# Kernel optimization log

Hardware: AMD Instinct MI355X
Metric: run time of the kernel (lower is better)

Reference implementation:

```python
"""Hybrid YOCO-style decoder trunk: chunked causal gMLP spatial-gating layer(s) first, then sliding-window GQA layer(s) with attention sinks that all read one shared K/V.

Inputs: x (BATCH, SEQ, D_MODEL) float32 plus per-layer parameters (see setup_inputs).
Output: (BATCH, SEQ, D_MODEL).
"""
import jax, jax.numpy as jnp
from jax import lax

D_MODEL = 1024
BATCH = 4
SEQ = 4096
DEPTH = 2

N_A_LAYERS = DEPTH // 2
N_B_LAYERS = DEPTH - N_A_LAYERS
CHUNK = 128
A_EXPAND = 2
A_WIDTH = A_EXPAND * D_MODEL
A_GROUPS = 16
A_GROUP_DIM = A_WIDTH // A_GROUPS
HEAD_DIM = 64
N_Q_HEADS = D_MODEL // HEAD_DIM
N_KV_HEADS = max(1, N_Q_HEADS // 8)
Q_PER_KV = N_Q_HEADS // N_KV_HEADS
B_WIDTH = N_Q_HEADS * HEAD_DIM
KV_WIDTH = N_KV_HEADS * HEAD_DIM
WINDOW = 128
ROPE_THETA = 10000.0
EPS = 1e-5


def rms_norm(x, g):
    xf = x.astype(jnp.float32)
    y = xf * lax.rsqrt(jnp.mean(xf * xf, axis=-1, keepdims=True) + EPS) * g.astype(jnp.float32)
    return y.astype(x.dtype)


def layer_norm(x, g, b):
    xf = x.astype(jnp.float32)
    mu = jnp.mean(xf, axis=-1, keepdims=True)
    xc = xf - mu
    var = jnp.mean(xc * xc, axis=-1, keepdims=True)
    y = xc * lax.rsqrt(var + EPS) * g.astype(jnp.float32) + b.astype(jnp.float32)
    return y.astype(x.dtype)


def rotary(x, pos):
    dh = x.shape[-1]
    inv_freq = ROPE_THETA ** (-jnp.arange(0, dh, 2, dtype=jnp.float32) / dh)
    ang = pos[:, None] * inv_freq[None, :]
    cos = jnp.cos(ang)[None, :, None, :].astype(x.dtype)
    sin = jnp.sin(ang)[None, :, None, :].astype(x.dtype)
    x1, x2 = jnp.split(x, 2, axis=-1)
    return jnp.concatenate([x1 * cos - x2 * sin, x2 * cos + x1 * sin], axis=-1)


def band(t):
    b, s, h, d = t.shape
    blk = t.reshape(b, s // CHUNK, CHUNK, h, d)
    prev = jnp.concatenate([jnp.zeros_like(blk[:, :1]), blk[:, :-1]], axis=1)
    return jnp.concatenate([prev, blk], axis=2)


def gmlp_mixer(h, w_in, ln_g, ln_b, ws, bs, w_out):
    b, s, _ = h.shape
    nc = s // CHUNK
    z = h @ w_in
    u, v, g = jnp.split(z, 3, axis=-1)
    v = layer_norm(v, ln_g, ln_b)
    v = v.reshape(b, nc, CHUNK, A_GROUPS, A_GROUP_DIM)
    causal = jnp.tril(jnp.ones((CHUNK, CHUNK), dtype=bool))
    wsm = jnp.where(causal[None], ws, jnp.zeros_like(ws)).astype(v.dtype)
    sv = jnp.einsum('gts,bcsgd->bctgd', wsm, v) + bs.T[:, :, None].astype(v.dtype)
    sv = sv.reshape(b, s, A_WIDTH)
    y = u * sv * jax.nn.silu(g)
    return y @ w_out


def swa_mixer(h, k_band, v_band, pos, w_in, b_q, sinks, w_out):
    b, s, _ = h.shape
    nb = s // CHUNK
    z = h @ w_in
    q, g = jnp.split(z, 2, axis=-1)
    q = (q + b_q).reshape(b, s, N_Q_HEADS, HEAD_DIM)
    q = rotary(q, pos).reshape(b, nb, CHUNK, N_KV_HEADS, Q_PER_KV, HEAD_DIM)
    scores = jnp.einsum('bnqhrd,bnkhd->bnhrqk', q, k_band).astype(jnp.float32) * (HEAD_DIM ** -0.5)
    qi = jnp.arange(CHUNK)[:, None]
    kj = jnp.arange(2 * CHUNK)[None, :]
    rel = kj - CHUNK - qi
    in_window = (rel <= 0) & (rel > -WINDOW)
    key_valid = (jnp.arange(nb)[:, None] * CHUNK + jnp.arange(2 * CHUNK)[None, :] - CHUNK) >= 0
    mask = in_window[None] & key_valid[:, None, :]
    scores = jnp.where(mask[None, :, None, None], scores, -jnp.inf)
    sink = sinks.astype(jnp.float32).reshape(N_KV_HEADS, Q_PER_KV)[None, None, :, :, None, None]
    m = jnp.maximum(jnp.max(scores, axis=-1, keepdims=True), sink)
    p = jnp.exp(scores - m)
    denom = jnp.sum(p, axis=-1, keepdims=True) + jnp.exp(sink - m)
    p = (p / denom).astype(v_band.dtype)
    o = jnp.einsum('bnhrqk,bnkhd->bnqhrd', p, v_band).reshape(b, s, B_WIDTH)
    y = o * jax.nn.silu(g)
    return y @ w_out


def setup_inputs(seed: int = 0) -> dict:
    key = jax.random.key(seed)
    ks = jax.random.split(key, 20)
    f32 = jnp.float32
    nrm = lambda k, shp, sc: jax.random.normal(k, shp, f32) * sc
    return {
        "x": nrm(ks[0], (BATCH, SEQ, D_MODEL), 1.0),
        "a_norm_g": 1.0 + nrm(ks[1], (N_A_LAYERS, D_MODEL), 0.02),
        "a_w_in": nrm(ks[2], (N_A_LAYERS, D_MODEL, 3 * A_WIDTH), D_MODEL ** -0.5),
        "a_ln_g": 1.0 + nrm(ks[3], (N_A_LAYERS, A_WIDTH), 0.02),
        "a_ln_b": nrm(ks[4], (N_A_LAYERS, A_WIDTH), 0.02),
        "a_ws": nrm(ks[5], (N_A_LAYERS, A_GROUPS, CHUNK, CHUNK), 0.5 * CHUNK ** -0.5),
        "a_bs": 1.0 + nrm(ks[6], (N_A_LAYERS, A_GROUPS, CHUNK), 0.02),
        "a_w_out": nrm(ks[7], (N_A_LAYERS, A_WIDTH, D_MODEL), 0.5 * A_WIDTH ** -0.5),
        "kv_norm_g": 1.0 + nrm(ks[8], (D_MODEL,), 0.02),
        "w_kv": nrm(ks[9], (D_MODEL, 2 * KV_WIDTH), D_MODEL ** -0.5),
        "b_kv": nrm(ks[10], (2 * KV_WIDTH,), 0.02),
        "b_norm_g": 1.0 + nrm(ks[11], (N_B_LAYERS, D_MODEL), 0.02),
        "b_w_in": nrm(ks[12], (N_B_LAYERS, D_MODEL, 2 * B_WIDTH), D_MODEL ** -0.5),
        "b_bq": nrm(ks[13], (N_B_LAYERS, B_WIDTH), 0.02),
        "b_sinks": nrm(ks[14], (N_B_LAYERS, N_Q_HEADS), 1.0),
        "b_w_out": nrm(ks[15], (N_B_LAYERS, B_WIDTH, D_MODEL), B_WIDTH ** -0.5),
        "final_norm_g": 1.0 + nrm(ks[16], (D_MODEL,), 0.02),
    }


def reference(x, a_norm_g, a_w_in, a_ln_g, a_ln_b, a_ws, a_bs, a_w_out, kv_norm_g, w_kv, b_kv,
              b_norm_g, b_w_in, b_bq, b_sinks, b_w_out, final_norm_g):
    b, s, _ = x.shape
    pos = jnp.arange(s, dtype=jnp.float32)
    h = x
    k_band = None
    v_band = None
    for l in range(DEPTH):
        if l < N_A_LAYERS:
            i = l
            h = h + gmlp_mixer(rms_norm(h, a_norm_g[i]), a_w_in[i], a_ln_g[i], a_ln_b[i],
                               a_ws[i], a_bs[i], a_w_out[i])
        else:
            if l == N_A_LAYERS:
                kv = rms_norm(h, kv_norm_g) @ w_kv + b_kv
                k, v = jnp.split(kv, 2, axis=-1)
                k = rotary(k.reshape(b, s, N_KV_HEADS, HEAD_DIM), pos)
                v = v.reshape(b, s, N_KV_HEADS, HEAD_DIM)
                k_band = band(k)
                v_band = band(v)
            i = l - N_A_LAYERS
            h = h + swa_mixer(rms_norm(h, b_norm_g[i]), k_band, v_band, pos,
                              b_w_in[i], b_bq[i], b_sinks[i], b_w_out[i])
    return rms_norm(h, final_norm_g)
```

## Files before the change

### kernel.hip

```cpp
#include <hip/hip_runtime.h>
#include <hip/hip_cooperative_groups.h>
#include <cstdio>
#include <cstdint>
#include <cmath>
namespace cg = cooperative_groups;
namespace pg8 {
#define PG8_LAS __attribute__((address_space(3)))
typedef unsigned short bf16_t;
typedef short bf16x8 __attribute__((ext_vector_type(8)));
typedef float f32x4 __attribute__((ext_vector_type(4)));
typedef unsigned u32x4 __attribute__((ext_vector_type(4)));
constexpr int BM = 256, BK = 64, HALF = 128, HTB = HALF * BK * 2  , STAGE_BYTES = 8 * HTB, NXCD = 8, WGM = 8;

__host__ __device__ __forceinline__ int lds_byte(int r, int c) { const int st = (r >> 4) * 2 + (c >> 5), rr = r & 15, cc = c & 31, ob = rr * 64 + cc * 2; return st * 1024 + (ob ^ (((ob >> 9) & 1) << 5)); }
__host__ __device__ __forceinline__ void stage_rc(int b, int& R, int& C) { const int st = b / 1024, sb = b % 1024, swz = sb ^ (((sb >> 9) & 1) << 5); R = (st >> 1) * 16 + swz / 64; C = (st & 1) * 32 + (swz % 64) / 2; }
__host__ __device__ __forceinline__ int perm32(int rho) { const int n = rho >> 4, i = rho & 15; return 8 * (i >> 2) + 4 * n + (i & 3); }

struct Unit { int pm, pn; };
struct Gemm { const bf16_t* A; const bf16_t* Bt; int M, N, K; };

struct StaticOrder {
    int nM, nN, nwg, G, c;
    __host__ __device__ void init(int M, int N, int G_, int c_) { nM = M / BM; nN = N / BM; nwg = nM * nN; G = G_; c = c_; }
    __host__ __device__ bool next(int i, Unit& u) const {
// ... 130 lines not shown
    const size_t tstep = 2 * hstep;
    const unsigned ldsw = (unsigned)wid * 1024u;
    const int aoff = lds_byte(wr * 64 + fr, fq * 8), boff = lds_byte(wc * 32 + fr, fq * 8);
#define PG8_SA(b, h) (((b) * 2 + (h)) * HTB)
#define PG8_SB(b, h) ((4 + (b) * 2 + (h)) * HTB)
#define PG8_STAGE(bufoff, gbase, voff) do { _Pragma("unroll") for (int _i = 0; _i < 2; ++_i) \
        __builtin_amdgcn_global_load_lds((const unsigned*)((const char*)(gbase) + (voff)[_i]), (PG8_LAS unsigned*)(lds + (bufoff) + ldsw + _i * 8192), 16, 0, 0); } while (0)
#define PG8_LDA(dst, b, h) do { _Pragma("unroll") for (int m = 0; m < 4; ++m) _Pragma("unroll") for (int k = 0; k < 2; ++k) dst[m][k] = *(const PG8_LAS bf16x8*)(lds + PG8_SA(b, h) + aoff + m * 2048 + k * 1024); } while (0)
#define PG8_LDB(dst, b, h) do { _Pragma("unroll") for (int n = 0; n < 2; ++n) _Pragma("unroll") for (int k = 0; k < 2; ++k) dst[n][k] = *(const PG8_LAS bf16x8*)(lds + PG8_SB(b, h) + boff + n * 2048 + k * 1024); } while (0)
#define PG8_MMA(ai, bj, At, Bt) do { __builtin_amdgcn_s_setprio(1); _Pragma("unroll") for (int m = 0; m < 4; ++m) _Pragma("unroll") for (int n = 0; n < 2; ++n) _Pragma("unroll") for (int k = 0; k < 2; ++k) \
        acc[ai][bj][m][n] = __builtin_amdgcn_mfma_f32_16x16x32_bf16(Bt[n][k], At[m][k], acc[ai][bj][m][n], 0, 0, 0); __builtin_amdgcn_s_setprio(0); } while (0)
#define PG8_WAIT_V(n) asm volatile("s_waitcnt vmcnt(" #n ")" ::: "memory")
#define PG8_WAIT_L(n) asm volatile("s_waitcnt lgkmcnt(" #n ")" ::: "memory")
#define PG8_BAR __builtin_amdgcn_s_barrier()
#define PG8_SCHED __builtin_amdgcn_sched_barrier(0)
    Unit cur, nxt; int ui = 0;
    if (!S.next(0, cur)) return;
    f32x4 acc[2][2][4][2];
#pragma unroll
    for (int a = 0; a < 2; ++a)
#pragma unroll
        for (int b = 0; b < 2; ++b)
#pragma unroll
            for (int m = 0; m < 4; ++m)
#pragma unroll
                for (int n = 0; n < 2; ++n) acc[a][b][m][n] = (f32x4){0.f, 0.f, 0.f, 0.f};
    bf16x8 At[4][2], B0[2][2], B1[2][2];
    const char* cA = (const char*)g.A + (size_t)cur.pm * tstep; const char* cB = (const char*)g.Bt + (size_t)cur.pn * tstep;
    S.a_ready(cur);
    if constexpr (SP2) {
        PG8_STAGE(PG8_SB(0, 0), cB, voffB); PG8_STAGE(PG8_SB(0, 1), cB + hstep, voffB); PG8_STAGE(PG8_SA(0, 0), cA, voffA); PG8_STAGE(PG8_SA(0, 1), cA + hstep, voffA);
        if (wr == 1) PG8_BAR;
        PG8_WAIT_V(2); PG8_BAR;
        PG8_STAGE(PG8_SB(1, 0), cB + kstep, voffB); PG8_STAGE(PG8_SA(1, 0), cA + kstep, voffA); PG8_STAGE(PG8_SB(1, 1), cB + hstep + kstep, voffB);
        PG8_WAIT_V(6); PG8_BAR;
    } else {
        PG8_STAGE(PG8_SB(0, 0), cB, voffB); PG8_STAGE(PG8_SA(0, 0), cA, voffA); PG8_STAGE(PG8_SB(0, 1), cB + hstep, voffB); PG8_STAGE(PG8_SA(0, 1), cA + hstep, voffA);
        if (wr == 1) PG8_BAR;
        PG8_WAIT_V(4); PG8_BAR;
        PG8_STAGE(PG8_SB(1, 0), cB + kstep, voffB); PG8_STAGE(PG8_SA(1, 0), cA + kstep, voffA); PG8_STAGE(PG8_SB(1, 1), cB + hstep + kstep, voffB);
        PG8_WAIT_V(6); PG8_BAR;
    }
    for (;;) {
        const bool has_next = S.next(ui + 1, nxt);
        const char* nA = has_next ? (const char*)g.A + (size_t)nxt.pm * tstep : cA; const char* nB = has_next ? (const char*)g.Bt + (size_t)nxt.pn * tstep : cB;
        for (int t = 0; t < nt; t += 2) {
            const bool last = (t == nt - 2);
            const char* a1 = cA + (size_t)(t + 1) * kstep;
            const char* a2 = last ? nA : cA + (size_t)(t + 2) * kstep; const char* b2 = last ? nB : cB + (size_t)(t + 2) * kstep;
            const char* a3 = a2 + kstep; const char* b3 = b2 + kstep;
            if (last && has_next) S.a_ready(nxt);
            if constexpr (SP2) {
            PG8_LDB(B0, 0, 0); PG8_LDB(B1, 0, 1); PG8_SCHED; PG8_LDA(At, 0, 0); PG8_STAGE(PG8_SA(1, 1), a1 + hstep, voffA);
            PG8_WAIT_V(8); PG8_WAIT_L(0); PG8_BAR; PG8_MMA(0, 0, At, B0); PG8_MMA(0, 1, At, B1); PG8_BAR; PG8_SCHED;
            PG8_LDA(At, 0, 1); PG8_STAGE(PG8_SB(0, 0), b2, voffB); PG8_STAGE(PG8_SB(0, 1), b2 + hstep, voffB); PG8_STAGE(PG8_SA(0, 0), a2, voffA);
            PG8_WAIT_V(8); PG8_WAIT_L(0); PG8_BAR; PG8_MMA(1, 0, At, B0); PG8_MMA(1, 1, At, B1); PG8_BAR; PG8_SCHED;
            PG8_LDB(B0, 1, 0); PG8_LDB(B1, 1, 1); PG8_SCHED; PG8_LDA(At, 1, 0); PG8_STAGE(PG8_SA(0, 1), a2 + hstep, voffA);
            PG8_WAIT_V(8); PG8_WAIT_L(0); PG8_BAR; PG8_MMA(0, 0, At, B0); PG8_MMA(0, 1, At, B1); PG8_BAR; PG8_SCHED;
            PG8_LDA(At, 1, 1); PG8_STAGE(PG8_SB(1, 0), b3, voffB); PG8_STAGE(PG8_SB(1, 1), b3 + hstep, voffB); PG8_STAGE(PG8_SA(1, 0), a3, voffA);
            PG8_WAIT_V(8); PG8_WAIT_L(0); PG8_BAR; PG8_MMA(1, 0, At, B0); PG8_MMA(1, 1, At, B1); PG8_BAR; PG8_SCHED;
            } else {
            PG8_LDB(B0, 0, 0); PG8_SCHED; PG8_LDA(At, 0, 0); PG8_STAGE(PG8_SA(1, 1), a1 + hstep, voffA);
            PG8_WAIT_L(8); PG8_BAR; PG8_WAIT_L(0); PG8_MMA(0, 0, At, B0); PG8_BAR; PG8_SCHED;
            PG8_LDB(B1, 0, 1); PG8_STAGE(PG8_SB(0, 0), b2, voffB);
            PG8_BAR; PG8_WAIT_L(0); PG8_MMA(0, 1, At, B1); PG8_BAR;
            PG8_LDA(At, 0, 1); PG8_STAGE(PG8_SA(0, 0), a2, voffA);
            PG8_BAR; PG8_WAIT_L(0); PG8_MMA(1, 0, At, B0); PG8_BAR; PG8_SCHED;
            PG8_STAGE(PG8_SB(0, 1), b2 + hstep, voffB);
            PG8_WAIT_V(6); PG8_BAR; PG8_MMA(1, 1, At, B1); PG8_BAR;
            PG8_LDB(B0, 1, 0); PG8_SCHED; PG8_LDA(At, 1, 0); PG8_STAGE(PG8_SA(0, 1), a2 + hstep, voffA);
            PG8_WAIT_L(8); PG8_BAR; PG8_WAIT_L(0); PG8_MMA(0, 0, At, B0); PG8_BAR; PG8_SCHED;
            PG8_LDB(B1, 1, 1); PG8_STAGE(PG8_SB(1, 0), b3, voffB);
            PG8_BAR; PG8_WAIT_L(0); PG8_MMA(0, 1, At, B1); PG8_BAR;
            PG8_LDA(At, 1, 1); PG8_STAGE(PG8_SA(1, 0), a3, voffA);
            PG8_BAR; PG8_WAIT_L(0); PG8_MMA(1, 0, At, B0); PG8_BAR; PG8_SCHED;
            PG8_STAGE(PG8_SB(1, 1), b3 + hstep, voffB);
            PG8_WAIT_V(6); PG8_BAR; PG8_MMA(1, 1, At, B1); PG8_BAR;
            }
        }
        if constexpr (ALIGN_EPI) { if (wr == 0) PG8_BAR; }
        if constexpr (!Epi::AFTER_DRAIN) { E(acc, cur, wr, wc, fr, fq); S.done(cur); }
        if (!has_next) break;
#pragma unroll
        for (int a = 0; a < 2; ++a)
#pragma unroll
            for (int b = 0; b < 2; ++b)
#pragma unroll
                for (int m = 0; m < 4; ++m)
#pragma unroll
                    for (int n = 0; n < 2; ++n) acc[a][b][m][n] = (f32x4){0.f, 0.f, 0.f, 0.f};
        cur = nxt; cA = nA; cB = nB; ++ui;
        if constexpr (ALIGN_EPI) { if (wr == 1) PG8_BAR; }
    }
    PG8_WAIT_V(0);
    if constexpr (!ALIGN_EPI) { if (wr == 0) PG8_BAR; }
    PG8_BAR;
    if constexpr (Epi::AFTER_DRAIN) { E.fused(acc, cur, wr, wc, fr, fq, lds, wid, lane); S.done(cur); }
#undef PG8_SA
#undef PG8_SB
#undef PG8_STAGE
#undef PG8_LDA
#undef PG8_LDB
#undef PG8_MMA
#undef PG8_WAIT_V
#undef PG8_WAIT_L
#undef PG8_BAR
#undef PG8_SCHED
}
}

constexpr int M = 16384, DM = 1024, SEQ = 4096, AW = 2048, NZ = 6144, NQKV = 2304;
constexpr float EPS = 1e-5f, LOG2E = 1.4426950408889634f;
constexpr size_t MiB = 1u << 20;
constexpr size_t WS_WIN = 1 * MiB;
constexpr size_t WS_WOA = 13 * MiB;
constexpr size_t WS_WCAT = 17 * MiB;
constexpr size_t WS_WOB = 22 * MiB;
constexpr size_t WS_WSM = 24 * MiB;
constexpr size_t WS_ROT = 25 * MiB;
constexpr size_t WS_ST1 = 26 * MiB;
constexpr size_t WS_ST2 = 30 * MiB;
constexpr size_t WS_ST3 = 31 * MiB;
constexpr size_t WS_Z = 32 * MiB;
constexpr size_t WS_XN = 224 * MiB;
constexpr size_t WS_H = 32 * MiB;
constexpr size_t WS_HB = 96 * MiB;
constexpr size_t WS_Q = 128 * MiB;
constexpr size_t WS_G = 160 * MiB;
constexpr size_t WS_K = 192 * MiB;
constexpr size_t WS_V = 196 * MiB;
constexpr size_t WS_Y2 = 224 * MiB;
constexpr size_t WS_END = 256 * MiB;
constexpr int LDS_BYTES = 131072 + 1024;

#define LAS __attribute__((address_space(3)))
typedef unsigned short bf16;
typedef float f32x2 __attribute__((ext_vector_type(2)));
typedef float f32x4 __attribute__((ext_vector_type(4)));
typedef float f32x16 __attribute__((ext_vector_type(16)));
typedef unsigned u32x2 __attribute__((ext_vector_type(2)));
typedef unsigned u32x4 __attribute__((ext_vector_type(4)));
typedef short bf16x8 __attribute__((ext_vector_type(8)));
typedef short s16x4 __attribute__((ext_vector_type(4)));

__device__ __forceinline__ unsigned pk2(float lo, float hi) { return pg8::pkbf(lo, hi); }
__device__ __forceinline__ float bflo(unsigned w) { return __uint_as_float(w << 16); }
__device__ __forceinline__ float bfhi(unsigned w) { return __uint_as_float(w & 0xffff0000u); }
__device__ __forceinline__ float silu(float x) { return x * __builtin_amdgcn_rcpf(1.0f + __builtin_amdgcn_exp2f(-x * LOG2E)); }
__device__ __forceinline__ float wave_sum(float v) {
#pragma unroll
    for (int o = 1; o < 64; o <<= 1) v += __shfl_xor(v, o);
    return v;
}

__device__ __forceinline__ int rot_phys(int L) {
    const int hit = (L >> 6) & 3, d = L & 63, n = d >> 5, i = d & 31, wlo = i >> 4, i16 = i & 15;
    const int bj = hit >> 1, wc = (hit & 1) * 2 + wlo;
    return 128 * bj + 32 * wc + 16 * n + i16;
}
__device__ __forceinline__ int wrow(int mode, int n) {
    if (mode == 2) return n < 1024 ? ((n & ~255) + rot_phys(n & 255)) : n;
    if (mode == 3) return n < 128 ? (2048 + rot_phys(n)) : (2048 + n);
    return n;
}
__device__ __forceinline__ void p0_transpose_item(const float* W, int K, int N, bf16* WT, const float* gain, int mode, LAS float* scr, int item, int lane) {
    const int nblk = N / 32, kb = item / nblk, nb = item % nblk, k0 = 64 * kb, n0 = 32 * nb;
    float wv[32];
#pragma unroll
    for (int i = 0; i < 32; ++i) { const int kk = 2 * i + (lane >> 5); wv[i] = W[(size_t)(k0 + kk) * N + n0 + (lane & 31)]; }
    if (gain) {
#pragma unroll
        for (int i = 0; i < 32; ++i) wv[i] *= gain[k0 + 2 * i + (lane >> 5)]; }
#pragma unroll
    for (int i = 0; i < 32; ++i) { const int kk = 2 * i + (lane >> 5); scr[kk * 33 + (lane & 31)] = wv[i]; }
    asm volatile("s_waitcnt lgkmcnt(0)" ::: "memory");
    const int c = lane & 7;
#pragma unroll
    for (int j = 0; j < 4; ++j) { const int n = (lane >> 3) + 8 * j; const LAS float* s = scr + (8 * c) * 33 + n;
        u32x4 o; o.x = pk2(s[0 * 33], s[1 * 33]); o.y = pk2(s[2 * 33], s[3 * 33]); o.z = pk2(s[4 * 33], s[5 * 33]); o.w = pk2(s[6 * 33], s[7 * 33]);
        *(u32x4*)(WT + (size_t)wrow(mode, n0 + n) * K + k0 + 8 * c) = o; }
    asm volatile("s_waitcnt lgkmcnt(0)" ::: "memory");
}

#define XB_TMO      128
#define XB_XCNT(j)  (256  + 64 * (j))
#define XB_XSUB(j)  (1280 + 64 * (j))
#define XB_XGEN(j)  (2304 + 64 * (j))
#define XB_TOP      3328
#define XB_TOPGEN   3392
#define XCD_BAR_WORDS 3456
#define XB_SPIN_CAP (1u << 18)

__device__ __forceinline__ unsigned xb_ld(unsigned* p)              { return __hip_atomic_load(p, __ATOMIC_RELAXED, __HIP_MEMORY_SCOPE_AGENT); }
__device__ __forceinline__ unsigned xb_add(unsigned* p, unsigned v) { return __hip_atomic_fetch_add(p, v, __ATOMIC_RELAXED, __HIP_MEMORY_SCOPE_AGENT); }
__device__ __forceinline__ unsigned xb_xcc_id() { return (unsigned)__builtin_amdgcn_s_getreg((3 << 11) | 20) & 0xFu; }
#define XB_SPIN(cond, bar) do { unsigned _sp = 0; while (cond) { __builtin_amdgcn_s_sleep(1); \
    if ((++_sp & 255u) == 0u) { if (xb_ld(&(bar)[XB_TMO])) break; if (_sp > XB_SPIN_CAP) { atomicAdd(&(bar)[XB_TMO], 1u); break; } } } } while (0)

struct XcdBarrier {
    unsigned* bar; unsigned x;
    volatile LAS unsigned* st;
};

__device__ __forceinline__ XcdBarrier xcd_barrier_post(unsigned* bar, volatile LAS unsigned* st) {
    XcdBarrier b; b.bar = bar; b.x = xb_xcc_id(); b.st = st;
    if (threadIdx.x == 0) (void)xb_add(&bar[XB_XCNT(b.x)], 1u);
    return b;
}
__device__ __forceinline__ void xcd_barrier_complete(unsigned* bar, unsigned x, unsigned& nloc, unsigned& nx) {
    const unsigned G = gridDim.x * gridDim.y * gridDim.z;
    unsigned sum, cnt, mine, sp = 0u;
    for (;;) {
        sum = 0u; cnt = 0u; mine = 0u;
#pragma unroll
        for (unsigned j = 0; j < 16; ++j) { const unsigned c = xb_ld(&bar[XB_XCNT(j)]); sum += c; cnt += (c > 0u) ? 1u : 0u; mine = (j == x) ? c : mine; }
        if (sum == G) break;
        __builtin_amdgcn_s_sleep(1);
        if ((++sp & 255u) == 0u) { if (xb_ld(&bar[XB_TMO])) break; if (sp > XB_SPIN_CAP) { atomicAdd(&bar[XB_TMO], 1u); break; } }
    }
    nloc = mine > 0u ? mine : 1u; nx = cnt > 0u ? cnt : 1u;
}

__device__ __forceinline__ void xcd_barrier(const XcdBarrier& b) {
    asm volatile("s_waitcnt vmcnt(0)" ::: "memory");
    __syncthreads();
    if (threadIdx.x == 0) {
        unsigned* bar = b.bar;
        __builtin_amdgcn_s_waitcnt(0);
        unsigned nloc = b.st[0], nx = b.st[1];
        if (nloc == 0u) { xcd_barrier_complete(bar, b.x, nloc, nx); b.st[0] = nloc; b.st[1] = nx; }
        const unsigned old = xb_add(&bar[XB_XSUB(b.x)], 1u);
        const unsigned gen = old / nloc;
        if (old + 1u == (gen + 1u) * nloc) {
            __builtin_amdgcn_fence(__ATOMIC_RELEASE, "agent");
            asm volatile("s_waitcnt vmcnt(0)" ::: "memory");
            const unsigned og = xb_add(&bar[XB_TOP], 1u);
            const unsigned tg = og / nx;
            if (og + 1u == (tg + 1u) * nx) xb_add(&bar[XB_TOPGEN], 1u);
            else XB_SPIN(xb_ld(&bar[XB_TOPGEN]) == tg, bar);
            __builtin_amdgcn_fence(__ATOMIC_ACQUIRE, "agent");
            xb_add(&bar[XB_XGEN(b.x)], 1u);
            asm volatile("s_waitcnt vmcnt(0)" ::: "memory");
        } else {
            XB_SPIN(xb_ld(&bar[XB_XGEN(b.x)]) == gen, bar);
            __builtin_amdgcn_fence(__ATOMIC_ACQUIRE, "agent");
            asm volatile("s_waitcnt vmcnt(0)" ::: "memory");
        }
    }
    __syncthreads();
}

struct Args { const float* in[17]; float* out; unsigned char* ws; float inv_freq[32]; int mask; int alt; };

__device__ __forceinline__ void p0_prologue(const Args& a, LAS unsigned char* lds, int bid, int G) {
    const int tid = threadIdx.x, lane = tid & 63, wave = tid >> 6;
    LAS float* scr = (LAS float*)(lds + wave * 16384);
    const int gw = bid * 8 + wave, NGW = G * 8;
    unsigned char* ws = a.ws;
    constexpr int I0 = (1024 / 64) * (6144 / 32), I1 = (2048 / 64) * (1024 / 32), I2 = (1024 / 64) * (2048 / 32), I3 = (1024 / 64) * (256 / 32), I4 = (1024 / 64) * (1024 / 32);
    constexpr int NITEMS = I0 + I1 + I2 + I3 + I4;
    for (int it = gw; it < NITEMS; it += NGW) {
        int r = it;
        if (r < I0) { p0_transpose_item(a.in[2], 1024, 6144, (bf16*)(ws + WS_WIN), a.in[1], 0, scr, r, lane); continue; } r -= I0;
        if (r < I1) { p0_transpose_item(a.in[7], 2048, 1024, (bf16*)(ws + WS_WOA), nullptr, 1, scr, r, lane); continue; } r -= I1;
        if (r < I2) { p0_transpose_item(a.in[12], 1024, 2048, (bf16*)(ws + WS_WCAT), a.in[11], 2, scr, r, lane); continue; } r -= I2;
        if (r < I3) { p0_transpose_item(a.in[9], 1024, 256, (bf16*)(ws + WS_WCAT), a.in[8], 3, scr, r, lane); continue; } r -= I3;
        p0_transpose_item(a.in[15], 1024, 1024, (bf16*)(ws + WS_WOB), nullptr, 4, scr, r, lane);
    }
    const float* x = a.in[0]; bf16* XN = (bf16*)(ws + WS_XN);
    for (int m0 = gw * 4; m0 < M; m0 += NGW * 4) {
        f32x4 v[4][4]; float s2[4];
#pragma unroll
        for (int r = 0; r < 4; ++r) { const f32x4* xr = (const f32x4*)(x + (size_t)(m0 + r) * DM) + lane;
#pragma unroll
            for (int j = 0; j < 4; ++j) v[r][j] = xr[64 * j]; }
#pragma unroll
        for (int r = 0; r < 4; ++r) { s2[r] = 0.f;
#pragma unroll
            for (int j = 0; j < 4; ++j) s2[r] += (v[r][j][0] * v[r][j][0] + v[r][j][1] * v[r][j][1]) + (v[r][j][2] * v[r][j][2] + v[r][j][3] * v[r][j][3]); }
#pragma unroll
        for (int o = 1; o < 64; o <<= 1) {
#pragma unroll
            for (int r = 0; r < 4; ++r) s2[r] += __shfl_xor(s2[r], o); }
#pragma unroll
        for (int r = 0; r < 4; ++r) { const float rstd = 1.0f / sqrtf(s2[r] * (1.0f / DM) + EPS);
            u32x2* o8 = (u32x2*)(XN + (size_t)(m0 + r) * DM) + lane;
#pragma unroll
            for (int j = 0; j < 4; ++j) { u32x2 w; w.x = pk2(v[r][j][0] * rstd, v[r][j][1] * rstd); w.y = pk2(v[r][j][2] * rstd, v[r][j][3] * rstd); o8[64 * j] = w; } }
    }
    const int gt = bid * 512 + tid, NGT = G * 512;
    { const float* wsf = a.in[5]; bf16* wsm = (bf16*)(ws + WS_WSM);
      for (int e = gt; e < 16 * 128 * 128 / 2; e += NGT) { const int idx = 2 * e, s = idx & 127, t = (idx >> 7) & 127;
          const f32x2 w = *(const f32x2*)(wsf + idx); *(unsigned*)(wsm + idx) = pk2(s <= t ? w[0] : 0.f, (s + 1) <= t ? w[1] : 0.f); } }
    { float* rot = (float*)(ws + WS_ROT);
      for (int e = gt; e < SEQ * 32; e += NGT) { const int pos = e >> 5, i = e & 31;
          float inv = 0.f;
#pragma unroll
          for (int k = 0; k < 32; ++k) if (i == k) inv = a.inv_freq[k];
          const float ang = (float)pos * inv;
          const double rev = (double)ang * 0.15915494309189535; const float fr = (float)(rev - rint(rev));
          f32x2 cs; cs[0] = __builtin_amdgcn_cosf(fr); cs[1] = __builtin_amdgcn_sinf(fr); *(f32x2*)(rot + (size_t)e * 2) = cs; } }
}

__device__ __forceinline__ void spatial_phase(LAS unsigned char* lds, const bf16* Z, const float* st1, const bf16* wsm, const float* ln_g, const float* ln_b, const float* bs, bf16* Y, int bid, int G) {
    const int tid = threadIdx.x, lane = tid & 63, wid = tid >> 6, fr = lane & 15, fq = lane >> 4;
    constexpr int VS = 136;
    LAS bf16* vnT = (LAS bf16*)lds;
    LAS f32x2* stat = (LAS f32x2*)(lds + 128 * VS * 2);
    const int dw = wid & 1, tw = wid >> 1;
    for (int unit = bid; unit < 2048; unit += G) {
        const int c = unit >> 4, g = unit & 15, row0 = c * 128, ch0 = g * 128;
        if (tid < 128) {
            const f32x4* p = (const f32x4*)(st1 + (size_t)(row0 + tid) * 64);
            float s = 0.f, q = 0.f;
#pragma unroll
            for (int i = 0; i < 16; ++i) { const f32x4 v = p[i]; s += v[0] + v[2]; q += v[1] + v[3]; }
            const float mean = s * (1.0f / AW), var = q * (1.0f / AW) - mean * mean;
            f32x2 o; o[0] = mean; o[1] = 1.0f / sqrtf(var + EPS); stat[tid] = o;
        }
        __syncthreads();
#pragma unroll
        for (int k = 0; k < 2; ++k) {
            const int it = tid + 512 * k, a2 = (it >> 4) * 2, cg8 = (it & 15) * 8;
            const bf16* p0 = Z + (size_t)(row0 + a2) * NZ + AW + ch0 + cg8;
            const u32x4 r0 = *(const u32x4*)p0, r1 = *(const u32x4*)(p0 + NZ);
            const f32x2 s0 = stat[a2], s1 = stat[a2 + 1];
            const f32x4 g0 = *(const f32x4*)(ln_g + ch0 + cg8), g1 = *(const f32x4*)(ln_g + ch0 + cg8 + 4);
            const f32x4 b0 = *(const f32x4*)(ln_b + ch0 + cg8), b1 = *(const f32x4*)(ln_b + ch0 + cg8 + 4);
#pragma unroll
            for (int e = 0; e < 8; ++e) {
                const unsigned w0 = r0[e >> 1], w1 = r1[e >> 1];
                const float v0 = (e & 1) ? bfhi(w0) : bflo(w0), v1 = (e & 1) ? bfhi(w1) : bflo(w1);
                const float gg = e < 4 ? g0[e & 3] : g1[e & 3], bb = e < 4 ? b0[e & 3] : b1[e & 3];
                const float n0 = (v0 - s0[0]) * s0[1] * gg + bb, n1 = (v1 - s1[0]) * s1[1] * gg + bb;
                *(LAS unsigned*)(vnT + (cg8 + e) * VS + a2) = pk2(n0, n1);
            }
        }
        __syncthreads();
        f32x4 acc[4][2];
#pragma unroll
        for (int m = 0; m < 4; ++m)
#pragma unroll
            for (int n = 0; n < 2; ++n) acc[m][n] = (f32x4){0.f, 0.f, 0.f, 0.f};
        for (int ks = 0; ks <= tw; ++ks) {
            bf16x8 A[4], B[2];
#pragma unroll
            for (int m = 0; m < 4; ++m) A[m] = *(const LAS bf16x8*)(vnT + (64 * dw + 16 * m + fr) * VS + 32 * ks + 8 * fq);
#pragma unroll
            for (int n = 0; n < 2; ++n) B[n] = *(const bf16x8*)(wsm + ((size_t)g * 128 + 32 * tw + 16 * n + fr) * 128 + 32 * ks + 8 * fq);
#pragma unroll
            for (int m = 0; m < 4; ++m)
#pragma unroll
                for (int n = 0; n < 2; ++n) acc[m][n] = __builtin_amdgcn_mfma_f32_16x16x32_bf16(A[m], B[n], acc[m][n], 0, 0, 0);
        }
#pragma unroll
        for (int n = 0; n < 2; ++n) { const int t = 32 * tw + 16 * n + fr; const size_t row = (size_t)(row0 + t); const float bias = bs[g * 128 + t];
#pragma unroll
            for (int m = 0; m < 4; ++m) { const int col = ch0 + 64 * dw + 16 * m + 4 * fq;
                const u32x2 uu = *(const u32x2*)(Z + row * NZ + col), gt = *(const u32x2*)(Z + row * NZ + 2 * AW + col);
                const f32x4 sv = acc[m][n] + bias;
                const float y0 = bflo(uu.x) * sv[0] * silu(bflo(gt.x)), y1 = bfhi(uu.x) * sv[1] * silu(bfhi(gt.x));
                const float y2 = bflo(uu.y) * sv[2] * silu(bflo(gt.y)), y3 = bfhi(uu.y) * sv[3] * silu(bfhi(gt.y));
                u32x2 w; w.x = pk2(y0, y1); w.y = pk2(y2, y3); *(u32x2*)(Y + row * AW + col) = w; } }
        __syncthreads();
    }
}

__device__ __forceinline__ int crow(int r, int hi) { return (r & 3) + 8 * (r >> 2) + 4 * hi; }
__device__ __forceinline__ void attn_phase(LAS unsigned char* lds, const bf16* Q, const bf16* Gt, const bf16* Kb, const bf16* Vb, const float* sinks, bf16* Y2, int bid, int G) {
    const int tid = threadIdx.x, lane = tid & 63, wid = tid >> 6, q31 = lane & 31, hi = lane >> 5;
    constexpr int KS = 72, VS = 264;
    LAS bf16* Ks = (LAS bf16*)lds;
    LAS bf16* Vt = (LAS bf16*)(lds + 256 * KS * 2);
    const float NEG = -INFINITY;
    for (int unit = bid; unit < 256; unit += G) {
        const int kvh = unit & 1, n = (unit >> 1) & 31, b = unit >> 6;
        const int row0 = b * SEQ + n * 128;
#pragma unroll
        for (int k = 0; k < 4; ++k) { const int idx = tid + 512 * k, r = idx >> 3, c8 = (idx & 7) * 8;
            u32x4 v = (u32x4){0u, 0u, 0u, 0u};
            if (n > 0 || r >= 128) v = *(const u32x4*)(Kb + (size_t)(row0 - 128 + r) * 128 + kvh * 64 + c8);
            *(LAS u32x4*)(Ks + r * KS + c8) = v; }
#pragma unroll
        for (int k = 0; k < 2; ++k) { const int it = tid + 512 * k, a2 = (it >> 3) * 2, d8 = (it & 7) * 8;
            u32x4 r0 = (u32x4){0u, 0u, 0u, 0u}, r1 = r0;
            if (n > 0 || a2 >= 128) { const bf16* p = Vb + (size_t)(row0 - 128 + a2) * 128 + kvh * 64 + d8; r0 = *(const u32x4*)p; r1 = *(const u32x4*)(p + 128); }
#pragma unroll
            for (int e = 0; e < 8; ++e) { const unsigned w0 = r0[e >> 1], w1 = r1[e >> 1];
                const unsigned lo = (e & 1) ? (w0 >> 16) : (w0 & 0xffffu), hh = (e & 1) ? (w1 & 0xffff0000u) : (w1 << 16);
                *(LAS unsigned*)(Vt + (d8 + e) * VS + a2) = lo | hh; } }
        __syncthreads();
        const int hq = kvh * 8 + wid; const float sink2 = sinks[hq] * LOG2E;
#pragma unroll 1
        for (int qb = 0; qb < 4; ++qb) {
            const size_t grow = (size_t)(row0 + 32 * qb + q31);
            bf16x8 qf[4];
#pragma unroll
            for (int d0 = 0; d0 < 4; ++d0) qf[d0] = *(const bf16x8*)(Q + grow * 1024 + hq * 64 + 16 * d0 + 8 * hi);
            f32x16 s[5];
#pragma unroll
            for (int i = 0; i < 5; ++i) {
#pragma unroll
                for (int r = 0; r < 16; ++r) s[i][r] = 0.f;
#pragma unroll
                for (int d0 = 0; d0 < 4; ++d0) { const bf16x8 kf = *(const LAS bf16x8*)(Ks + (32 * (qb + i) + q31) * KS + 16 * d0 + 8 * hi);
                    s[i] = __builtin_amdgcn_mfma_f32_32x32x16_bf16(kf, qf[d0], s[i], 0, 0, 0); } }
#pragma unroll
            for (int r = 0; r < 16; ++r) { const int cr = crow(r, hi); if (!(cr > q31)) s[0][r] = NEG; if (cr > q31) s[4][r] = NEG; }
            if (n == 0) {
#pragma unroll
                for (int i = 0; i < 4; ++i) if (qb + i < 4) {
#pragma unroll
                    for (int r = 0; r < 16; ++r) s[i][r] = NEG; } }
            float mx = sink2;
#pragma unroll
            for (int i = 0; i < 5; ++i)
#pragma unroll
                for (int r = 0; r < 16; ++r) mx = fmaxf(mx, s[i][r]);
            mx = fmaxf(mx, __shfl_xor(mx, 32));
            float sum = 0.f;
#pragma unroll
            for (int i = 0; i < 5; ++i)
#pragma unroll
                for (int r = 0; r < 16; ++r) { const float p = __builtin_amdgcn_exp2f(s[i][r] - mx); s[i][r] = p; sum += p; }
            sum += __shfl_xor(sum, 32);
            const float inv = 1.0f / (sum + __builtin_amdgcn_exp2f(sink2 - mx));
            f32x16 o[2];
#pragma unroll
            for (int r = 0; r < 16; ++r) { o[0][r] = 0.f; o[1][r] = 0.f; }
#pragma unroll
            for (int i = 0; i < 5; ++i)
#pragma unroll
                for (int sl = 0; sl < 2; ++sl) {
                    u32x4 pw; pw.x = pk2(s[i][8 * sl + 0], s[i][8 * sl + 1]); pw.y = pk2(s[i][8 * sl + 2], s[i][8 * sl + 3]); pw.z = pk2(s[i][8 * sl + 4], s[i][8 * sl + 5]); pw.w = pk2(s[i][8 * sl + 6], s[i][8 * sl + 7]);
                    const bf16x8 pf = __builtin_bit_cast(bf16x8, pw);
#pragma unroll
                    for (int dh = 0; dh < 2; ++dh) { const LAS bf16* vb = Vt + (32 * dh + q31) * VS + 32 * (qb + i) + 16 * sl + 4 * hi;
                        const s16x4 lo = *(const LAS s16x4*)vb, h4 = *(const LAS s16x4*)(vb + 8);
                        const bf16x8 vf = (bf16x8){lo[0], lo[1], lo[2], lo[3], h4[0], h4[1], h4[2], h4[3]};
                        o[dh] = __builtin_amdgcn_mfma_f32_32x32x16_bf16(vf, pf, o[dh], 0, 0, 0); } }
#pragma unroll
            for (int dh = 0; dh < 2; ++dh)
#pragma unroll
                for (int rg = 0; rg < 4; ++rg) { const size_t off = grow * 1024 + hq * 64 + 32 * dh + 8 * rg + 4 * hi;
                    const u32x2 gt = *(const u32x2*)(Gt + off);
                    const float y0 = o[dh][4 * rg + 0] * inv * silu(bflo(gt.x)), y1 = o[dh][4 * rg + 1] * inv * silu(bfhi(gt.x));
                    const float y2 = o[dh][4 * rg + 2] * inv * silu(bflo(gt.y)), y3 = o[dh][4 * rg + 3] * inv * silu(bfhi(gt.y));
                    u32x2 w; w.x = pk2(y0, y1); w.y = pk2(y2, y3); *(u32x2*)(Y2 + off) = w; }
        }
        __syncthreads();
    }
}

__global__ void __launch_bounds__(512, 2) yoco_fwd(Args a) {
    extern __shared__ __attribute__((aligned(16))) unsigned char lds_raw[];
    LAS unsigned char* lds = (LAS unsigned char*)lds_raw;
    const int bid = blockIdx.x, G = gridDim.x;
    unsigned char* ws = a.ws;
    volatile LAS unsigned* MISC = (volatile LAS unsigned*)(lds + 131072);
    if (threadIdx.x < 4) MISC[threadIdx.x] = 0u;
    __syncthreads();
    XcdBarrier bar = xcd_barrier_post((unsigned*)ws, MISC);
    if (a.mask == 0x40000000) { cg::grid_group grid = cg::this_grid(); grid.sync(); }
    float* OUT = a.alt ? (float*)(ws + WS_Q) : a.out;
    bf16* Ybuf = (bf16*)OUT;

    if (a.mask & 1) p0_prologue(a, lds, bid, G);
    if (a.mask & 256) xcd_barrier(bar);

    if (a.mask & 2) {
        pg8::Gemm g{(const bf16*)(ws + WS_XN), (const bf16*)(ws + WS_WIN), M, NZ, DM}; pg8::StaticOrder S; S.init(M, NZ, G, bid);
        pg8::EpiZ E{(bf16*)(ws + WS_Z), (float*)(ws + WS_ST1)};
        pg8::gemm_phase<pg8::EpiZ, pg8::StaticOrder, true, true>(lds, g, S, E);
    }
    if (a.mask & 256) xcd_barrier(bar);

    if (a.mask & 4) spatial_phase(lds, (const bf16*)(ws + WS_Z), (const float*)(ws + WS_ST1), (const bf16*)(ws + WS_WSM), a.in[3], a.in[4], a.in[6], Ybuf, bid, G);
    if (a.mask & 256) xcd_barrier(bar);

    if (a.mask & 8) {
        pg8::Gemm g{Ybuf, (const bf16*)(ws + WS_WOA), M, DM, AW}; pg8::StaticOrder S; S.init(M, DM, G, bid);
        pg8::EpiRes E{a.in[0], (float*)(ws + WS_H), (bf16*)(ws + WS_HB), (float*)(ws + WS_ST2)};
        pg8::gemm_phase<pg8::EpiRes, pg8::StaticOrder, true, true>(lds, g, S, E);
    }
    if (a.mask & 256) xcd_barrier(bar);

    if (a.mask & 16) {
        pg8::Gemm g{(const bf16*)(ws + WS_HB), (const bf16*)(ws + WS_WCAT), M, NQKV, DM}; pg8::StaticOrder S; S.init(M, NQKV, G, bid);
        pg8::EpiQKV E{(const float*)(ws + WS_ST2), (const float*)(ws + WS_ROT), a.in[13], a.in[10], (bf16*)(ws + WS_Q), (bf16*)(ws + WS_G), (bf16*)(ws + WS_K), (bf16*)(ws + WS_V)};
        pg8::gemm_phase<pg8::EpiQKV, pg8::StaticOrder, true, true>(lds, g, S, E);
    }
    if (a.mask & 256) xcd_barrier(bar);

    if (a.mask & 32) attn_phase(lds, (const bf16*)(ws + WS_Q), (const bf16*)(ws + WS_G), (const bf16*)(ws + WS_K), (const bf16*)(ws + WS_V), a.in[14], (bf16*)(ws + WS_Y2), bid, G);
    if (a.mask & 256) xcd_barrier(bar);

    if (a.mask & 64) {
        pg8::Gemm g{(const bf16*)(ws + WS_Y2), (const bf16*)(ws + WS_WOB), M, DM, DM}; pg8::StaticOrder S; S.init(M, DM, G, bid);
        pg8::EpiRes E{(const float*)(ws + WS_H), OUT, nullptr, (float*)(ws + WS_ST3)};
        pg8::gemm_phase<pg8::EpiRes, pg8::StaticOrder, true, true>(lds, g, S, E);
    }
    if (a.mask & 256) xcd_barrier(bar);

    if (a.mask & 128) {
        const int lane = threadIdx.x & 63, gw = bid * 8 + (threadIdx.x >> 6), NGW = G * 8;
        const float* st3 = (const float*)(ws + WS_ST3); const f32x4* gp = (const f32x4*)a.in[16] + lane;
        f32x4 gv[4];
#pragma unroll
        for (int j = 0; j < 4; ++j) gv[j] = gp[64 * j];
        for (int m = gw; m < M; m += NGW) {
            const f32x4* p = (const f32x4*)(st3 + (size_t)m * 16); const f32x4 s4 = (p[0] + p[1]) + (p[2] + p[3]);
            const float rstd = 1.0f / sqrtf(((s4[0] + s4[1]) + (s4[2] + s4[3])) * (1.0f / DM) + EPS);
            const f32x4* xr = (const f32x4*)(a.out + (size_t)m * DM) + lane; f32x4* xo = (f32x4*)(OUT + (size_t)m * DM) + lane;
#pragma unroll
            for (int j = 0; j < 4; ++j) xo[64 * j] = xr[64 * j] * rstd * gv[j];
        }
    }
}

extern "C" void kernel_launch(void* const* d_in, const int* in_sizes, int n_in, void* d_out, int out_size, void* d_ws, size_t ws_size, hipStream_t stream) {
    static int grid = 0;
    if (grid == 0) {
        if (n_in != 17 || in_sizes[0] != M * DM || out_size != M * DM || ws_size < WS_END) { fprintf(stderr, "kernel_launch: unexpected shapes (n_in %d, in0 %d, out %d, ws %zu)\n", n_in, n_in > 0 ? in_sizes[0] : -1, out_size, ws_size); grid = -1; return; }
        int dev = 0, cus = 0, per_cu = 0;
        hipGetDevice(&dev); hipDeviceGetAttribute(&cus, hipDeviceAttributeMultiprocessorCount, dev);
        hipFuncSetAttribute((const void*)yoco_fwd, hipFuncAttributeMaxDynamicSharedMemorySize, LDS_BYTES);
        hipOccupancyMaxActiveBlocksPerMultiprocessor(&per_cu, (const void*)yoco_fwd, 512, LDS_BYTES);
        (void)hipGetLastError();
        if (per_cu < 1) per_cu = 1;
        grid = cus * 1;
        if (grid <= 0) grid = 256;
    }
    if (grid < 0) return;
    Args a{};
    for (int i = 0; i < 17; ++i) a.in[i] = (const float*)d_in[i];
    a.out = (float*)d_out; a.ws = (unsigned char*)d_ws;
    for (int i = 0; i < 32; ++i) a.inv_freq[i] = powf(10000.0f, -(float)(2 * i) / 64.0f);
    a.mask = 0x1ff; a.alt = 0;
    (void)hipMemsetAsync(d_ws, 0, 16384, stream);
    void* args[] = {&a};
    hipError_t e = hipLaunchCooperativeKernel((const void*)yoco_fwd, dim3(grid), dim3(512), args, LDS_BYTES, stream);
    if (e != hipSuccess) fprintf(stderr, "cooperative launch failed: %s (grid %d)\n", hipGetErrorString(e), grid);
#ifdef PROBE_MASK
    a.mask = PROBE_MASK; a.alt = 1;
    (void)hipMemsetAsync(d_ws, 0, 16384, stream);
    e = hipLaunchCooperativeKernel((const void*)yoco_fwd, dim3(grid), dim3(512), args, LDS_BYTES, stream);
#endif
}
```

Before: 688.9 us.

## Software-pipeline spatial gating phase with double-buffered LDS and register-resident weights

Restructures the gMLP spatial-gating phase so each block keeps a fixed group, which lets it hold the causal weight tiles in registers and precompute all LayerNorm stats up front. The normalized V tile is double-buffered in LDS, with the next chunk's global loads and normalization overlapped with the current chunk's MFMA and epilogue. V is stored row-major and read with ds_read_tr16 transpose loads, and the u/gate operands are prefetched before the matmul. The goal is to remove a barrier per unit and hide global latency, at the cost of higher register and LDS use. It also assumes the grid size G is a multiple of 16 so the group stays fixed per block, and that the stat buffer fits the per-block unit count.

```diff
diff --git a/kernel.hip b/kernel.hip
--- a/kernel.hip
+++ b/kernel.hip
@@ -456,68 +456,89 @@
           f32x2 cs; cs[0] = __builtin_amdgcn_cosf(fr); cs[1] = __builtin_amdgcn_sinf(fr); *(f32x2*)(rot + (size_t)e * 2) = cs; } }
 }
 
+typedef short v4i16_t __attribute__((ext_vector_type(4)));
+__device__ __forceinline__ s16x4 lds_tr(const LAS bf16* p) { return __builtin_bit_cast(s16x4, __builtin_amdgcn_ds_read_tr16_b64_v4i16((LAS v4i16_t*)p)); }
 __device__ __forceinline__ void spatial_phase(LAS unsigned char* lds, const bf16* Z, const float* st1, const bf16* wsm, const float* ln_g, const float* ln_b, const float* bs, bf16* Y, int bid, int G) {
     const int tid = threadIdx.x, lane = tid & 63, wid = tid >> 6, fr = lane & 15, fq = lane >> 4;
-    constexpr int VS = 136;
-    LAS bf16* vnT = (LAS bf16*)lds;
-    LAS f32x2* stat = (LAS f32x2*)(lds + 128 * VS * 2);
+    constexpr int VS = 136, VBUF = 128 * VS * 2;
+    LAS f32x2* stat = (LAS f32x2*)(lds + 2 * VBUF);
     const int dw = wid & 1, tw = wid >> 1;
-    for (int unit = bid; unit < 2048; unit += G) {
-        const int c = unit >> 4, g = unit & 15, row0 = c * 128, ch0 = g * 128;
-        if (tid < 128) {
-            const f32x4* p = (const f32x4*)(st1 + (size_t)(row0 + tid) * 64);
-            float s = 0.f, q = 0.f;
-#pragma unroll
-            for (int i = 0; i < 16; ++i) { const f32x4 v = p[i]; s += v[0] + v[2]; q += v[1] + v[3]; }
-            const float mean = s * (1.0f / AW), var = q * (1.0f / AW) - mean * mean;
-            f32x2 o; o[0] = mean; o[1] = 1.0f / sqrtf(var + EPS); stat[tid] = o;
+    const int nunits = (2048 - bid + G - 1) / G;
+    const int g = bid & 15, ch0 = g * 128;
+    for (int idx = tid; idx < nunits * 128; idx += 512) {
+        const int c = (bid + (idx >> 7) * G) >> 4;
+        const f32x4* p = (const f32x4*)(st1 + (size_t)(c * 128 + (idx & 127)) * 64);
+        float s = 0.f, q = 0.f;
+#pragma unroll
+        for (int i = 0; i < 16; ++i) { const f32x4 v = p[i]; s += v[0] + v[2]; q += v[1] + v[3]; }
+        const float mean = s * (1.0f / AW), var = q * (1.0f / AW) - mean * mean;
+        f32x2 o; o[0] = mean; o[1] = 1.0f / sqrtf(var + EPS); stat[idx] = o;
+    }
+    bf16x8 Bw[4][2];
+#pragma unroll
+    for (int ks = 0; ks < 4; ++ks)
+#pragma unroll
+        for (int n = 0; n < 2; ++n) { Bw[ks][n] = (bf16x8){0, 0, 0, 0, 0, 0, 0, 0};
+            if (ks <= tw) Bw[ks][n] = *(const bf16x8*)(wsm + ((size_t)g * 128 + 32 * tw + 16 * n + fr) * 128 + 32 * ks + 8 * fq); }
+    const int cg8 = (tid & 15) * 8, ar = (tid >> 4) * 2;
+    const f32x4 g0 = *(const f32x4*)(ln_g + ch0 + cg8), g1 = *(const f32x4*)(ln_g + ch0 + cg8 + 4);
+    const f32x4 b0 = *(const f32x4*)(ln_b + ch0 + cg8), b1 = *(const f32x4*)(ln_b + ch0 + cg8 + 4);
+    float bias[2];
+#pragma unroll
+    for (int n = 0; n < 2; ++n) bias[n] = bs[g * 128 + 32 * tw + 16 * n + fr];
+    u32x4 vr[4];
+#define SP_LOADV(i_) do { const int c_ = (bid + (i_) * G) >> 4; const bf16* p_ = Z + (size_t)(c_ * 128 + ar) * NZ + AW + ch0 + cg8; \
+        vr[0] = *(const u32x4*)p_; vr[1] = *(const u32x4*)(p_ + NZ); vr[2] = *(const u32x4*)(p_ + (size_t)64 * NZ); vr[3] = *(const u32x4*)(p_ + (size_t)65 * NZ); } while (0)
+#define SP_NORM(i_) do { LAS bf16* vb_ = (LAS bf16*)(lds + ((i_) & 1) * VBUF); \
+        _Pragma("unroll") for (int r_ = 0; r_ < 4; ++r_) { const int row_ = ar + (r_ & 1) + 64 * (r_ >> 1); const f32x2 st_ = stat[(i_) * 128 + row_]; const u32x4 w_ = vr[r_]; u32x4 o_; \
+            _Pragma("unroll") for (int e_ = 0; e_ < 4; ++e_) { const f32x4 gg_ = e_ < 2 ? g0 : g1, bb_ = e_ < 2 ? b0 : b1; \
+                const float n0_ = (bflo(w_[e_]) - st_[0]) * st_[1] * gg_[(2 * e_) & 3] + bb_[(2 * e_) & 3], n1_ = (bfhi(w_[e_]) - st_[0]) * st_[1] * gg_[(2 * e_ + 1) & 3] + bb_[(2 * e_ + 1) & 3]; \
+                o_[e_] = pk2(n0_, n1_); } \
+            *(LAS u32x4*)(vb_ + row_ * VS + cg8) = o_; } } while (0)
+    SP_LOADV(0);
+    __syncthreads();
+    SP_NORM(0);
+    __syncthreads();
+    for (int i = 0; i < nunits; ++i) {
+        const int c = (bid + i * G) >> 4, row0 = c * 128;
+        if (i + 1 < nunits) SP_LOADV(i + 1);
+        u32x2 ur[2][4], gr[2][4];
+#pragma unroll
+        for (int n = 0; n < 2; ++n)
+#pragma unroll
+            for (int m = 0; m < 4; ++m) { const bf16* p = Z + (size_t)(row0 + 32 * tw + 16 * n + fr) * NZ + ch0 + 64 * dw + 16 * m + 4 * fq;
+                ur[n][m] = *(const u32x2*)p; gr[n][m] = *(const u32x2*)(p + 2 * AW); }
+        f32x4 acc[4][2];
+#pragma unroll
+        for (int m = 0; m < 4; ++m)
+#pragma unroll
+            for (int n = 0; n < 2; ++n) acc[m][n] = (f32x4){0.f, 0.f, 0.f, 0.f};
+        const LAS bf16* vb = (const LAS bf16*)(lds + (i & 1) * VBUF) + (8 * fq + (fr >> 2)) * VS + 64 * dw + 4 * (fr & 3);
+#pragma unroll
+        for (int ks = 0; ks < 4; ++ks) if (ks <= tw) {
+            bf16x8 A[4];
+#pragma unroll
+            for (int m = 0; m < 4; ++m) { const s16x4 lo = lds_tr(vb + (32 * ks) * VS + 16 * m), h4 = lds_tr(vb + (32 * ks + 4) * VS + 16 * m);
+                A[m] = (bf16x8){lo[0], lo[1], lo[2], lo[3], h4[0], h4[1], h4[2], h4[3]}; }
+#pragma unroll
+            for (int m = 0; m < 4; ++m)
+#pragma unroll
+                for (int n = 0; n < 2; ++n) acc[m][n] = __builtin_amdgcn_mfma_f32_16x16x32_bf16(A[m], Bw[ks][n], acc[m][n], 0, 0, 0);
         }
-        __syncthreads();
-#pragma unroll
-        for (int k = 0; k < 2; ++k) {
-            const int it = tid + 512 * k, a2 = (it >> 4) * 2, cg8 = (it & 15) * 8;
-            const bf16* p0 = Z + (size_t)(row0 + a2) * NZ + AW + ch0 + cg8;
-            const u32x4 r0 = *(const u32x4*)p0, r1 = *(const u32x4*)(p0 + NZ);
-            const f32x2 s0 = stat[a2], s1 = stat[a2 + 1];
-            const f32x4 g0 = *(const f32x4*)(ln_g + ch0 + cg8), g1 = *(const f32x4*)(ln_g + ch0 + cg8 + 4);
-            const f32x4 b0 = *(const f32x4*)(ln_b + ch0 + cg8), b1 = *(const f32x4*)(ln_b + ch0 + cg8 + 4);
-#pragma unroll
-            for (int e = 0; e < 8; ++e) {
-                const unsigned w0 = r0[e >> 1], w1 = r1[e >> 1];
-                const float v0 = (e & 1) ? bfhi(w0) : bflo(w0), v1 = (e & 1) ? bfhi(w1) : bflo(w1);
-                const float gg = e < 4 ? g0[e & 3] : g1[e & 3], bb = e < 4 ? b0[e & 3] : b1[e & 3];
-                const float n0 = (v0 - s0[0]) * s0[1] * gg + bb, n1 = (v1 - s1[0]) * s1[1] * gg + bb;
-                *(LAS unsigned*)(vnT + (cg8 + e) * VS + a2) = pk2(n0, n1);
-            }
-        }
-        __syncthreads();
-        f32x4 acc[4][2];
-#pragma unroll
-        for (int m = 0; m < 4; ++m)
-#pragma unroll
-            for (int n = 0; n < 2; ++n) acc[m][n] = (f32x4){0.f, 0.f, 0.f, 0.f};
-        for (int ks = 0; ks <= tw; ++ks) {
-            bf16x8 A[4], B[2];
-#pragma unroll
-            for (int m = 0; m < 4; ++m) A[m] = *(const LAS bf16x8*)(vnT + (64 * dw + 16 * m + fr) * VS + 32 * ks + 8 * fq);
-#pragma unroll
-            for (int n = 0; n < 2; ++n) B[n] = *(const bf16x8*)(wsm + ((size_t)g * 128 + 32 * tw + 16 * n + fr) * 128 + 32 * ks + 8 * fq);
-#pragma unroll
-            for (int m = 0; m < 4; ++m)
-#pragma unroll
-                for (int n = 0; n < 2; ++n) acc[m][n] = __builtin_amdgcn_mfma_f32_16x16x32_bf16(A[m], B[n], acc[m][n], 0, 0, 0);
-        }
-#pragma unroll
-        for (int n = 0; n < 2; ++n) { const int t = 32 * tw + 16 * n + fr; const size_t row = (size_t)(row0 + t); const float bias = bs[g * 128 + t];
+#pragma unroll
+        for (int n = 0; n < 2; ++n) { const size_t row = (size_t)(row0 + 32 * tw + 16 * n + fr);
 #pragma unroll
             for (int m = 0; m < 4; ++m) { const int col = ch0 + 64 * dw + 16 * m + 4 * fq;
-                const u32x2 uu = *(const u32x2*)(Z + row * NZ + col), gt = *(const u32x2*)(Z + row * NZ + 2 * AW + col);
-                const f32x4 sv = acc[m][n] + bias;
+                const u32x2 uu = ur[n][m], gt = gr[n][m];
+                const f32x4 sv = acc[m][n] + bias[n];
                 const float y0 = bflo(uu.x) * sv[0] * silu(bflo(gt.x)), y1 = bfhi(uu.x) * sv[1] * silu(bfhi(gt.x));
                 const float y2 = bflo(uu.y) * sv[2] * silu(bflo(gt.y)), y3 = bfhi(uu.y) * sv[3] * silu(bfhi(gt.y));
                 u32x2 w; w.x = pk2(y0, y1); w.y = pk2(y2, y3); *(u32x2*)(Y + row * AW + col) = w; } }
+        if (i + 1 < nunits) SP_NORM(i + 1);
         __syncthreads();
     }
+#undef SP_LOADV
+#undef SP_NORM
 }
 
 __device__ __forceinline__ int crow(int r, int hi) { return (r & 3) + 8 * (r >> 2) + 4 * hi; }
```

Result: faster. 657.7 us (-4.5%).
